# Kernel optimization log

Measured on AMD Instinct MI355X. Metric: run time of the kernel, lower is better.

The kernel has to match this reference:

```python
import jax, jax.numpy as jnp
from jax import lax
import numpy as np

D_MODEL = 1024
BATCH = 1
SEQ = 16384
DEPTH = 4
DEC_BATCH = 32
DEC_SEQ = 16
PAST_LEN = 4096

CHUNK = 64
N_META = 16
Q_BLOCK = 128
EPS = 1e-6
F32 = jnp.float32

MLA_HEADS = 8
QK_NOPE = 64
QK_ROPE = 32
V_HEAD = 64
Q_LORA = 384
KV_LORA = 256
ROPE_THETA = 10000.0
MLA_SCALE = (QK_NOPE + QK_ROPE) ** -0.5
MLA_WIDTH = MLA_HEADS * V_HEAD

GDN_HEADS = 4
GDN_DK = 128
GDN_DV = 128
CONV_W = 4
GDN_WIDTH = GDN_HEADS * GDN_DV
GDN_QKV = GDN_HEADS * (2 * GDN_DK + GDN_DV)

MIX_WIDTH = MLA_WIDTH + GDN_WIDTH
D_FF = -(-8 * D_MODEL // (3 * 256)) * 256

OFF_KV = Q_LORA
OFF_PE = OFF_KV + KV_LORA
OFF_QKV = OFF_PE + QK_ROPE
OFF_Z = OFF_QKV + GDN_QKV
OFF_B = OFF_Z + GDN_WIDTH
OFF_A = OFF_B + GDN_HEADS
IN_WIDTH = OFF_A + GDN_HEADS
IN_OFFSETS = (OFF_KV, OFF_PE, OFF_QKV, OFF_Z, OFF_B, OFF_A)


def rmsnorm(x, w):
    xf = x.astype(F32)
    y = xf * lax.rsqrt(jnp.mean(xf * xf, axis=-1, keepdims=True) + EPS)
    return (y * w.astype(F32)).astype(x.dtype)


def l2norm(x):
    xf = x.astype(F32)
    return xf * lax.rsqrt(jnp.sum(xf * xf, axis=-1, keepdims=True) + EPS)


def rope(x, pos):
    half = QK_ROPE // 2
    inv = ROPE_THETA ** (-jnp.arange(half, dtype=F32) / half)
    ang = pos[:, None] * inv[None, :]
    c = jnp.cos(ang)[None, :, None, :]
    s = jnp.sin(ang)[None, :, None, :]
    xf = x.astype(F32)
    x1, x2 = xf[..., :half], xf[..., half:]
    return jnp.concatenate([x1 * c - x2 * s, x1 * s + x2 * c], axis=-1).astype(x.dtype)


def causal_conv(xpad, w):
    L = xpad.shape[1] - (CONV_W - 1)
    y = xpad[:, 0:L] * w[0]
    for i in range(1, CONV_W):
        y = y + xpad[:, i:i + L] * w[i]
    return jax.nn.silu(y)


def mixer_front(x, pre_w, w_in_l, q_norm_l, kv_norm_l, w_uq_l):
    B, L, _ = x.shape
    xn = rmsnorm(x, pre_w)
    c_q, c_kv, k_rope, qkv, z, b, a = jnp.split(xn @ w_in_l, IN_OFFSETS, axis=-1)
    q = (rmsnorm(c_q, q_norm_l) @ w_uq_l).reshape(B, L, MLA_HEADS, QK_NOPE + QK_ROPE)
    return q, rmsnorm(c_kv, kv_norm_l), k_rope, qkv, z, b, a


def mla_prompt(q, c_kv, k_rope, w_uk_l, w_uv_l, pos, cid):
    B, L = q.shape[:2]
    q_pe = rope(q[..., QK_NOPE:], pos)
    k_pe = rope(k_rope[:, :, None, :], pos)
    k_nope = jnp.einsum('blc,chd->blhd', c_kv, w_uk_l)
    v = jnp.einsum('blc,chd->blhd', c_kv, w_uv_l)
    qf = jnp.concatenate([q[..., :QK_NOPE], q_pe], axis=-1)
    kf = jnp.concatenate([k_nope, jnp.broadcast_to(k_pe, (B, L, MLA_HEADS, QK_ROPE))], axis=-1)
    s_m = jnp.einsum('bqhd,bkhd->bhqk', qf[:, :N_META], kf[:, :N_META]).astype(F32) * MLA_SCALE
    o_m = jnp.einsum('bhqk,bkhd->bqhd', jax.nn.softmax(s_m, axis=-1).astype(v.dtype), v[:, :N_META])
    nq = (L - N_META) // Q_BLOCK
    qb = qf[:, N_META:].reshape(B, nq, Q_BLOCK, MLA_HEADS, QK_NOPE + QK_ROPE).transpose(1, 0, 2, 3, 4)
    qcid = cid[N_META:].reshape(nq, Q_BLOCK)

    def attend(args):
        qblk, qc = args
        s = jnp.einsum('bqhd,bkhd->bhqk', qblk, kf).astype(F32) * MLA_SCALE
        s = jnp.where((cid[None, :] <= qc[:, None])[None, None], s, -jnp.inf)
        p = jax.nn.softmax(s, axis=-1).astype(v.dtype)
        return jnp.einsum('bhqk,bkhd->bqhd', p, v)

    o_f = lax.map(attend, (qb, qcid))
    o_f = o_f.transpose(1, 0, 2, 3, 4).reshape(B, L - N_META, MLA_HEADS, V_HEAD)
    return jnp.concatenate([o_m, o_f], axis=1), k_pe[:, :, 0]


def mla_sample(q, c_kv, k_rope, cache_lat, cache_pe, w_uk_l, w_uv_l, pos):
    q_pe = rope(q[..., QK_NOPE:], pos)
    k_pe = rope(k_rope[:, :, None, :], pos)[:, :, 0]
    cache_lat = cache_lat.astype(c_kv.dtype)
    cache_pe = cache_pe.astype(k_pe.dtype)
    q_lat = jnp.einsum('bthd,chd->bthc', q[..., :QK_NOPE], w_uk_l)
    s_past = jnp.einsum('bthc,bsc->bhts', q_lat, cache_lat) + jnp.einsum('bthr,bsr->bhts', q_pe, cache_pe)
    s_new = jnp.einsum('bthc,bsc->bhts', q_lat, c_kv) + jnp.einsum('bthr,bsr->bhts', q_pe, k_pe)
    s = jnp.concatenate([s_past, s_new], axis=-1).astype(F32) * MLA_SCALE
    p = jax.nn.softmax(s, axis=-1).astype(c_kv.dtype)
    P = cache_lat.shape[1]
    o_lat = jnp.einsum('bhts,bsc->bthc', p[..., :P], cache_lat) + jnp.einsum('bhts,bsc->bthc', p[..., P:], c_kv)
    return jnp.einsum('bthc,chd->bthd', o_lat, w_uv_l), k_pe


def gdn_prepare(u, b, a, a_log_l, dt_bias_l):
    B, L, _ = u.shape
    q, k, v = jnp.split(u.astype(F32), [GDN_HEADS * GDN_DK, 2 * GDN_HEADS * GDN_DK], axis=-1)
    q = l2norm(q.reshape(B, L, GDN_HEADS, GDN_DK)) * (GDN_DK ** -0.5)
    k = l2norm(k.reshape(B, L, GDN_HEADS, GDN_DK))
    v = v.reshape(B, L, GDN_HEADS, GDN_DV)
    beta = jax.nn.sigmoid(b.astype(F32))
    g = -jnp.exp(a_log_l.astype(F32)) * jax.nn.softplus(a.astype(F32) + dt_bias_l.astype(F32))
    return q, k, v, g, beta


def gdn_chunked(q, k, v, g, beta, s0, chunk):
    B, L, H, DK = q.shape
    N = L // chunk
    blk = lambda t: t.reshape((B, N, chunk) + t.shape[2:]).transpose((1, 0, 3, 2) + tuple(range(4, t.ndim + 1)))
    q, k, v, g, beta = blk(q), blk(k), blk(v), blk(g), blk(beta)
    gc = jnp.cumsum(g, axis=-1)
    tri = jnp.tril(jnp.ones((chunk, chunk), bool))
    strict = jnp.tril(jnp.ones((chunk, chunk), bool), k=-1)
    decay = jnp.exp(jnp.where(tri, gc[..., :, None] - gc[..., None, :], -jnp.inf))
    kk = jnp.einsum('nbhid,nbhjd->nbhij', k, k)
    m = jnp.where(strict, beta[..., :, None] * kk * decay, 0.0)
    eye = jnp.eye(chunk, dtype=F32)
    t_mat = lax.linalg.triangular_solve(eye + m, jnp.broadcast_to(eye, m.shape), left_side=True, lower=True)
    u = jnp.einsum('nbhij,nbhjd->nbhid', t_mat, v * beta[..., None])
    w = jnp.einsum('nbhij,nbhjd->nbhid', t_mat, k * (beta * jnp.exp(gc))[..., None])
    qk = jnp.einsum('nbhid,nbhjd->nbhij', q, k) * decay
    qg = q * jnp.exp(gc)[..., None]
    kd = k * jnp.exp(gc[..., -1:] - gc)[..., None]
    glast = jnp.exp(gc[..., -1])

    def step(S, xs):
        u_c, w_c, qk_c, qg_c, kd_c, gl_c = xs
        v_new = u_c - jnp.einsum('bhcd,bhde->bhce', w_c, S)
        o = jnp.einsum('bhcd,bhde->bhce', qg_c, S) + jnp.einsum('bhij,bhje->bhie', qk_c, v_new)
        S = S * gl_c[..., None, None] + jnp.einsum('bhcd,bhce->bhde', kd_c, v_new)
        return S, o

    S, o = lax.scan(step, s0, (u, w, qk, qg, kd, glast))
    o = o.transpose(1, 0, 3, 2, 4).reshape(B, L, H, o.shape[-1])
    return o, S


def gdn_output(o, z, norm_l):
    B, L = o.shape[:2]
    zf = z.astype(F32).reshape(B, L, GDN_HEADS, GDN_DV)
    return (rmsnorm(o, norm_l) * jax.nn.silu(zf)).reshape(B, L, GDN_WIDTH)


def mixer_back(x, o_mla, o_gdn, w_o_l, post_mix_l, pre_ffn_l, w_gate_l, w_up_l, w_down_l, post_ffn_l):
    B, L, _ = x.shape
    mix = jnp.concatenate([o_mla.reshape(B, L, MLA_WIDTH).astype(x.dtype), o_gdn.astype(x.dtype)], axis=-1)
    h = x + rmsnorm(mix @ w_o_l, post_mix_l)
    hn = rmsnorm(h, pre_ffn_l)
    f = (jax.nn.silu(hn @ w_gate_l) * (hn @ w_up_l)) @ w_down_l
    return h + rmsnorm(f, post_ffn_l)


def setup_inputs(seed: int = 0) -> dict:
    key = jax.random.key(seed)
    k = jax.random.split(key, 32)
    nrm = lambda i, shape, scale: jax.random.normal(k[i], shape, F32) * scale
    gain = lambda i, shape: 1.0 + 0.02 * jax.random.normal(k[i], shape, F32)
    dt = jnp.exp(jax.random.uniform(k[14], (DEPTH, GDN_HEADS), F32, np.log(1e-3), np.log(1e-1)))
    return {
        'x_prompt': nrm(0, (BATCH, SEQ, D_MODEL), 1.0),
        'x_sample': nrm(1, (DEC_BATCH, DEC_SEQ, D_MODEL), 1.0),
        'cache_mla_latent': nrm(2, (DEPTH, DEC_BATCH, PAST_LEN, KV_LORA), 1.0),
        'cache_mla_krope': nrm(3, (DEPTH, DEC_BATCH, PAST_LEN, QK_ROPE), 1.0),
        'state_gdn': nrm(4, (DEPTH, DEC_BATCH, GDN_HEADS, GDN_DK, GDN_DV), 0.1),
        'state_gdn_conv': nrm(5, (DEPTH, DEC_BATCH, CONV_W - 1, GDN_QKV), 1.0),
        'meta_tokens': nrm(6, (N_META, D_MODEL), 1.0),
        'pre_mix_norm': gain(7, (DEPTH, D_MODEL)),
        'w_in': nrm(8, (DEPTH, D_MODEL, IN_WIDTH), D_MODEL ** -0.5),
        'q_norm': gain(9, (DEPTH, Q_LORA)),
        'kv_norm': gain(10, (DEPTH, KV_LORA)),
        'w_uq': nrm(11, (DEPTH, Q_LORA, MLA_HEADS * (QK_NOPE + QK_ROPE)), Q_LORA ** -0.5),
        'w_uk': nrm(12, (DEPTH, KV_LORA, MLA_HEADS, QK_NOPE), KV_LORA ** -0.5),
        'w_uv': nrm(13, (DEPTH, KV_LORA, MLA_HEADS, V_HEAD), KV_LORA ** -0.5),
        'conv_w': nrm(15, (DEPTH, CONV_W, GDN_QKV), CONV_W ** -0.5),
        'a_log': jnp.log(jax.random.uniform(k[16], (DEPTH, GDN_HEADS), F32, 1.0, 16.0)),
        'dt_bias': jnp.log(jnp.expm1(dt)),
        'gdn_norm': gain(17, (DEPTH, GDN_DV)),
        'w_o': nrm(18, (DEPTH, MIX_WIDTH, D_MODEL), MIX_WIDTH ** -0.5),
        'post_mix_norm': gain(19, (DEPTH, D_MODEL)),
        'pre_ffn_norm': gain(20, (DEPTH, D_MODEL)),
        'w_gate': nrm(21, (DEPTH, D_MODEL, D_FF), D_MODEL ** -0.5),
        'w_up': nrm(22, (DEPTH, D_MODEL, D_FF), D_MODEL ** -0.5),
        'w_down': nrm(23, (DEPTH, D_FF, D_MODEL), D_FF ** -0.5),
        'post_ffn_norm': gain(24, (DEPTH, D_MODEL)),
    }


def reference(x_prompt, x_sample, cache_mla_latent, cache_mla_krope, state_gdn, state_gdn_conv,
              meta_tokens, pre_mix_norm, w_in, q_norm, kv_norm, w_uq, w_uk, w_uv,
              conv_w, a_log, dt_bias, gdn_norm, w_o, post_mix_norm,
              pre_ffn_norm, w_gate, w_up, w_down, post_ffn_norm):
    B = x_prompt.shape[0]
    T = x_sample.shape[1]
    xp = jnp.concatenate([jnp.broadcast_to(meta_tokens.astype(x_prompt.dtype)[None], (B, N_META, D_MODEL)), x_prompt], axis=1)
    L = xp.shape[1]
    idx = jnp.arange(L)
    cid = jnp.where(idx < N_META, -1, (idx - N_META) // CHUNK)
    pos_p = idx.astype(F32)
    pos_s = (N_META + PAST_LEN + jnp.arange(T)).astype(F32)
    gpad = (-N_META) % CHUNK
# ... rest of the reference not shown
```

## Files before the change

kernel.hip:

```cpp
#include <hip/hip_runtime.h>
#include <hip/hip_cooperative_groups.h>
#include <cstdio>
namespace cg = cooperative_groups;

#ifndef ONE_LAUNCH
#define ONE_LAUNCH 1
#endif
#ifndef PROBE_MASK
#define PROBE_MASK 0
#endif
#ifndef PROBE_FLAGS
#define PROBE_FLAGS 0
#endif

#define DI __device__ __forceinline__
typedef unsigned short ushort_t;
typedef short bf16x8 __attribute__((ext_vector_type(8)));
typedef short s16x4 __attribute__((ext_vector_type(4)));
typedef float f32x16 __attribute__((ext_vector_type(16)));
typedef float f32x2v __attribute__((ext_vector_type(2)));
typedef __bf16 bf16x2v __attribute__((ext_vector_type(2)));
typedef unsigned u32x4 __attribute__((ext_vector_type(4)));
#define MFMA(a, b, c) __builtin_amdgcn_mfma_f32_32x32x16_bf16((a), (b), (c), 0, 0, 0)

// ... 353 lines not shown
    if (rm < T_O) { tconv_tile(P.w_o + (size_t)l * 1024 * 1024, 1024, 1024, Wl + E_WT_O, 1024, 3, Wl + E_WT_OS, rm / 16, rm % 16, smem); continue; }
    rm -= T_O;
    if (rm < T_G) { tconv_tile(P.w_gate + (size_t)l * 1024 * DFF, 1024, DFF, Wl + E_WT_GU, 1024, 1, nullptr, rm / 44, rm % 44, smem); continue; }
    rm -= T_G;
    if (rm < T_U) { tconv_tile(P.w_up + (size_t)l * 1024 * DFF, 1024, DFF, Wl + E_WT_GU, 1024, 2, nullptr, rm / 44, rm % 44, smem); continue; }
    rm -= T_U;
    tconv_tile(P.w_down + (size_t)l * DFF * 1024, DFF, 1024, Wl + E_WT_DOWN, DFF, 0, nullptr, rm / 16, rm % 16, smem);
  }
  const int gt = blockIdx.x * 256 + tid, gs = gridDim.x * 256;
  for (int l = 0; l < 4; ++l) {
    ushort_t* Wl = W + (size_t)l * E_WL;
    for (int i = gt; i < 384 * 768; i += gs) Wl[E_WUQ_BF + i] = f2bf(P.w_uq[(size_t)l * 384 * 768 + i]);
    for (int i = gt; i < 256 * 512; i += gs) { Wl[E_WUK_BF + i] = f2bf(P.w_uk[(size_t)l * 256 * 512 + i]); Wl[E_WUV_BF + i] = f2bf(P.w_uv[(size_t)l * 256 * 512 + i]); }
  }
  float* X = (float*)(P.ws + O_X);
  ushort_t* XN = (ushort_t*)(P.ws + O_XN);
  const int lane = tid & 63, gw = blockIdx.x * 4 + (tid >> 6), nw = gridDim.x * 4;
  for (int row = gw; row < MTOT; row += nw) {
    const bool valid = row_valid(row);
    const float* src = nullptr;
    if (valid) {
      if (row >= SOFF) src = P.x_sample + (size_t)(row - SOFF) * 1024;
      else if (row < POFF + 16) src = P.meta + (size_t)(row - POFF) * 1024;
      else src = P.x_prompt + (size_t)(row - POFF - 16) * 1024;
    }
    float v[16];
#pragma unroll
    for (int j = 0; j < 4; ++j) {
      float4 t = valid ? *(const float4*)(src + 4 * lane + 256 * j) : make_float4(0.f, 0.f, 0.f, 0.f);
      v[4 * j] = t.x; v[4 * j + 1] = t.y; v[4 * j + 2] = t.z; v[4 * j + 3] = t.w;
    }
    norm_store_row(v, X + (size_t)row * 1024, XN + (size_t)row * 1024, P.pre_mix, lane, valid);
  }
}

DI void phase_prep1(const Params& P, char* smem) {
  ushort_t* W = (ushort_t*)(P.ws + O_W);
  for (int t = blockIdx.x; t < 4 * 176; t += gridDim.x) {
    const int l = t / 176; int rm = t % 176;
    ushort_t* Wl = W + (size_t)l * E_WL;
    if (rm < 48) {
      const int hd = rm / 6, mt = (rm % 6) / 3, nt = rm % 3;
      gemm_tile(Wl + E_WUK_BF + hd * 64, 512, Wl + E_WUQ_BF + hd * 96, 768, 64, mt * 128, nt * 128, smem,
                EpiBF16{Wl + E_WABS + (size_t)hd * 256 * 384, 384, 1.f});
    } else {
      rm -= 48;
      const int hd = rm / 16, mt = (rm % 16) / 2, nt = rm % 2;
      gemm_tile(Wl + E_WT_O + hd * 64, 1024, Wl + E_WUV_BF + hd * 64, 512, 64, mt * 128, nt * 128, smem,
                EpiBF16{Wl + E_WT_OS + hd * 256, 2560, 1.f});
    }
  }
}

DI void phase_rowpass(const Params& P, int l) {
  const ushort_t* PROJ = (const ushort_t*)(P.ws + O_PROJ);
  ushort_t* CQN = (ushort_t*)(P.ws + O_CQN); ushort_t* CKV = (ushort_t*)(P.ws + O_CKV); ushort_t* KPE = (ushort_t*)(P.ws + O_KPE);
  ushort_t* KF = (ushort_t*)(P.ws + O_KF);
  float* GQ = (float*)(P.ws + O_GQ); float* GK = (float*)(P.ws + O_GK); float* GV = (float*)(P.ws + O_GV);
  float* GB = (float*)(P.ws + O_GB); float* GG = (float*)(P.ws + O_GG);
  const int tid = get_tid(), lane = tid & 63, gw = blockIdx.x * 4 + (tid >> 6), nw = gridDim.x * 4;
  const float* cw = P.conv_w + (size_t)l * 4 * 1536;
  for (int row = gw; row < MTOT; row += nw) {
    const ushort_t* pr = PROJ + (size_t)row * INP;
    const bool isP = row < SOFF, valid = row_valid(row);
    const int tok = row - POFF, sb = (row - SOFF) >> 4, st = (row - SOFF) & 15;
    const float pos = row_pos(row);
    {
      float v[6], ss = 0.f;
#pragma unroll
      for (int j = 0; j < 6; ++j) { v[j] = bf2f(pr[lane + 64 * j]); ss += v[j] * v[j]; }
      ss = wave_sum(ss);
      const float rstd = rsqrtf(ss * (1.f / 384.f) + EPS);
#pragma unroll
      for (int j = 0; j < 6; ++j) CQN[(size_t)row * 384 + lane + 64 * j] = f2bf(v[j] * rstd * P.q_norm[l * 384 + lane + 64 * j]);
    }
    {
      float v[4], ss = 0.f;
#pragma unroll
      for (int j = 0; j < 4; ++j) { v[j] = bf2f(pr[OFF_KV + lane + 64 * j]); ss += v[j] * v[j]; }
      ss = wave_sum(ss);
      const float rstd = rsqrtf(ss * (1.f / 256.f) + EPS);
      float* olat = nullptr;
      if (valid) olat = isP ? P.out + OUT_PLAT + ((size_t)l * LTOK + tok) * 256 : P.out + OUT_SLAT + (((size_t)l * 32 + sb) * 16 + st) * 256;
#pragma unroll
      for (int j = 0; j < 4; ++j) {
        const float o = v[j] * rstd * P.kv_norm[l * 256 + lane + 64 * j];
        CKV[(size_t)row * 256 + lane + 64 * j] = f2bf(o);
        if (valid) olat[lane + 64 * j] = o;
      }
    }
    {
      const float x = bf2f(pr[OFF_PE + (lane & 31)]);
      const float pt = __shfl_xor(x, 16, 64);
      float sn, cs; sincosf(pos * rope_inv(lane & 15), &sn, &cs);
      const float o = ((lane & 31) < 16) ? (x * cs - pt * sn) : (pt * sn + x * cs);
      if (lane < 32) {
        const ushort_t ob = f2bf(o);
        KPE[(size_t)row * 32 + lane] = ob;
        if (valid) {
          if (isP) P.out[OUT_PPE + ((size_t)l * LTOK + tok) * 32 + lane] = o;
          else P.out[OUT_SPE + (((size_t)l * 32 + sb) * 16 + st) * 32 + lane] = o;
        }
        if (isP) {
#pragma unroll
          for (int hh = 0; hh < 8; ++hh) KF[(size_t)row * 768 + hh * 96 + 64 + lane] = ob;
        }
      }
    }
    {
      const float* cs = P.state_conv + ((size_t)l * 32 + (isP ? 0 : sb)) * 3 * 1536;
#pragma unroll 4
      for (int s = 0; s < 12; ++s) {
        float u2[2];
#pragma unroll
        for (int e = 0; e < 2; ++e) {
          const int ch = s * 128 + e * 64 + lane;
          float y = 0.f;
          if (valid) {
            const float x0 = bf2f(pr[OFF_QKV + ch]);
            float xm1, xm2, xm3;
            if (isP) {
              xm1 = bf2f(pr[OFF_QKV + ch - INP]); xm2 = bf2f(pr[OFF_QKV + ch - 2 * INP]); xm3 = bf2f(pr[OFF_QKV + ch - 3 * INP]);
              if (row >= PEND - 3) P.out[OUT_PCONV + ((size_t)l * 3 + (row - (PEND - 3))) * 1536 + ch] = x0;
            } else {
              xm1 = (st >= 1) ? bf2f(pr[OFF_QKV + ch - INP]) : cs[(size_t)(2 + st) * 1536 + ch];
              xm2 = (st >= 2) ? bf2f(pr[OFF_QKV + ch - 2 * INP]) : cs[(size_t)(1 + st) * 1536 + ch];
              xm3 = (st >= 3) ? bf2f(pr[OFF_QKV + ch - 3 * INP]) : cs[(size_t)(st) * 1536 + ch];
              if (st >= 13) P.out[OUT_SCONV + (((size_t)l * 32 + sb) * 3 + (st - 13)) * 1536 + ch] = x0;
            }
            y = cw[3 * 1536 + ch] * x0 + cw[2 * 1536 + ch] * xm1 + cw[1 * 1536 + ch] * xm2 + cw[ch] * xm3;
          }
          u2[e] = siluf(y);
        }
        const float a = u2[0], b = u2[1];
        if (s < 8) {
          const float ss = wave_sum(a * a + b * b);
          float sc = rsqrtf(ss + EPS);
          if (s < 4) sc *= 0.08838834764831845f;
          float* dst = (s < 4 ? GQ : GK) + (size_t)row * 512 + (s & 3) * 128;
          dst[lane] = a * sc; dst[lane + 64] = b * sc;
        } else {
          float* dst = GV + (size_t)row * 512 + (s - 8) * 128;
          dst[lane] = a; dst[lane + 64] = b;
        }
      }
    }
    if (lane < 4) {
      float beta = 0.f, g = 0.f;
      if (valid) {
        const float bb = bf2f(pr[OFF_B + lane]), aa = bf2f(pr[OFF_A + lane]) + P.dt_bias[l * 4 + lane];
        beta = 1.f / (1.f + expf(-bb));
        const float sp = aa > 20.f ? aa : log1pf(expf(aa));
        g = -expf(P.a_log[l * 4 + lane]) * sp;
      }
      GB[(size_t)row * 4 + lane] = beta; GG[(size_t)row * 4 + lane] = g;
    }
  }
}

DI void gdn_prep(const Params& P, int item, char* smem) {
  const float* GQ = (const float*)(P.ws + O_GQ); const float* GK = (const float*)(P.ws + O_GK); const float* GV = (const float*)(P.ws + O_GV);
  const float* GB = (const float*)(P.ws + O_GB); const float* GG = (const float*)(P.ws + O_GG);
  float* UT = (float*)(P.ws + O_UT) + (size_t)item * 8192;
  ushort_t* WN = (ushort_t*)(P.ws + O_WN) + (size_t)item * 8192;
  ushort_t* QG = (ushort_t*)(P.ws + O_QG) + (size_t)item * 8192;
  ushort_t* AN = (ushort_t*)(P.ws + O_AN) + (size_t)item * 16384;
  float* BN = (float*)(P.ws + O_BN) + (size_t)item * 16384;
  ushort_t* WTs = (ushort_t*)smem;
  ushort_t* UTs = WTs + 128 * 72;
  ushort_t* KDTs = (ushort_t*)(smem + 53248);
  ushort_t* QKM = (ushort_t*)(P.ws + O_QKM) + (size_t)item * 4096;
  float* GL = (float*)(P.ws + O_GL);
  ushort_t* Ks = (ushort_t*)smem;
  ushort_t* Qs = Ks + 64 * 136;
  float* Ms = (float*)(smem + 34816);
  float* gcs = (float*)(smem + 52224);
  float* bts = gcs + 64;
  float* egs = bts + 64;
  const int tid = get_tid(), lane = tid & 63, wave = tid >> 6, r = lane & 31, h = lane >> 5;
  const int n = item >> 2, hd = item & 3, row0 = 64 * n;
  __syncthreads();
  if (wave == 0) {
    float x = GG[(size_t)(row0 + lane) * 4 + hd];
    const float bt = GB[(size_t)(row0 + lane) * 4 + hd];
#pragma unroll
    for (int d = 1; d < 64; d <<= 1) { float y = __shfl_up(x, d, 64); if (lane >= d) x += y; }
    gcs[lane] = x; bts[lane] = bt; egs[lane] = expf(x);
    if (lane == 63) GL[item] = expf(x);
  }
#pragma unroll
  for (int i = 0; i < 8; ++i) {
    const int idx = tid + 256 * i, row = idx >> 5, c4 = (idx & 31) * 4;
    const float4 kv = *(const float4*)(GK + (size_t)(row0 + row) * 512 + hd * 128 + c4);
    const float4 qv = *(const float4*)(GQ + (size_t)(row0 + row) * 512 + hd * 128 + c4);
    *(uint2*)(Ks + row * 136 + c4) = make_uint2(pk2(kv.x, kv.y), pk2(kv.z, kv.w));
    *(uint2*)(Qs + row * 136 + c4) = make_uint2(pk2(qv.x, qv.y), pk2(qv.z, qv.w));
  }
  __syncthreads();
  {
    const int bi = wave >> 1, bj = wave & 1;
    f32x16 kk = zero16(), qk = zero16();
#pragma unroll
    for (int s = 0; s < 8; ++s) {
      const bf16x8 bfr = *(const bf16x8*)(Ks + (32 * bj + r) * 136 + 16 * s + 8 * h);
// ... 248 lines not shown
  for (int cb = 0; cb < 2; ++cb)
#pragma unroll
    for (int g = 0; g < 4; ++g) {
      const float4 t = *(const float4*)(UTg + (size_t)item * 8192 + (dv0 + r) * 64 + 32 * cb + 8 * g + 4 * h);
      vn[cb][4 * g] = t.x; vn[cb][4 * g + 1] = t.y; vn[cb][4 * g + 2] = t.z; vn[cb][4 * g + 3] = t.w;
    }
  bf16x8 Sp[4][2];
#pragma unroll
  for (int b = 0; b < 4; ++b)
#pragma unroll
    for (int sx = 0; sx < 2; ++sx) Sp[b][sx] = __builtin_bit_cast(bf16x8, SPK[((((size_t)item * 4 + wave) * 4 + b) * 2 + sx) * 64 + lane]);
  __syncthreads();
#pragma unroll
  for (int cb = 0; cb < 2; ++cb)
#pragma unroll
    for (int b = 0; b < 4; ++b)
#pragma unroll
      for (int sx = 0; sx < 2; ++sx) vn[cb] = MFMA(fragP(WNs + (32 * cb + r) * 136 + 32 * b + 16 * sx, h), Sp[b][sx], vn[cb]);
  bf16x8 Vp[2][2];
  Vp[0][0] = pack8<0>(vn[0]); Vp[0][1] = pack8<1>(vn[0]); Vp[1][0] = pack8<0>(vn[1]); Vp[1][1] = pack8<1>(vn[1]);
  f32x16 o[2];
#pragma unroll
  for (int cb = 0; cb < 2; ++cb) {
    o[cb] = zero16();
#pragma unroll
    for (int b = 0; b < 4; ++b)
#pragma unroll
      for (int sx = 0; sx < 2; ++sx) o[cb] = MFMA(fragP(QGs + (32 * cb + r) * 136 + 32 * b + 16 * sx, h), Sp[b][sx], o[cb]);
#pragma unroll
    for (int cb2 = 0; cb2 <= cb; ++cb2)
#pragma unroll
      for (int sx = 0; sx < 2; ++sx) o[cb] = MFMA(fragP(QKs + (32 * cb + r) * 72 + 32 * cb2 + 16 * sx, h), Vp[cb2][sx], o[cb]);
  }
  __syncthreads();
#pragma unroll
  for (int cb = 0; cb < 2; ++cb)
#pragma unroll
    for (int i = 0; i < 16; ++i) Os[(32 * cb + crow(i, h)) * 132 + dv0 + r] = o[cb][i];
  __syncthreads();
  const float gw0 = P.gdn_norm[l * 128 + lane], gw1 = P.gdn_norm[l * 128 + 64 + lane];
#pragma unroll 4
  for (int rr = 0; rr < 16; ++rr) {
    const int c = 16 * wave + rr, row = 64 * n + c;
    const float o0 = Os[c * 132 + lane], o1 = Os[c * 132 + 64 + lane];
    const float z0 = bf2f(PROJ[(size_t)row * INP + OFF_Z + hd * 128 + lane]), z1 = bf2f(PROJ[(size_t)row * INP + OFF_Z + hd * 128 + 64 + lane]);
    const float ss = wave_sum(o0 * o0 + o1 * o1);
    const float rstd = rsqrtf(ss * (1.f / 128.f) + EPS);
    MIX[(size_t)row * 1024 + 512 + hd * 128 + lane] = f2bf(o0 * rstd * gw0 * siluf(z0));
    MIX[(size_t)row * 1024 + 512 + hd * 128 + 64 + lane] = f2bf(o1 * rstd * gw1 * siluf(z1));
  }
}

template <int NDB>
DI void softmax_pv(f32x16 (&st)[2], f32x16 (&o)[NDB], float& m, float& l, const ushort_t* Vs, int vpitch, int vcol0, int lane) {
  const int h = lane >> 5, i16 = lane & 15, q = i16 >> 2, p = i16 & 3, blk = (lane >> 4) & 1;
  float mt = st[0][0];
#pragma unroll
  for (int kb = 0; kb < 2; ++kb)
#pragma unroll
    for (int i = 0; i < 16; ++i) mt = fmaxf(mt, st[kb][i]);
  mt = swap_max(mt);
  const float mn = fmaxf(m, mt);
  const float alpha = __builtin_amdgcn_exp2f(m - mn);
  m = mn;
  float ls = 0.f;
#pragma unroll
  for (int kb = 0; kb < 2; ++kb)
#pragma unroll
    for (int i = 0; i < 16; ++i) { const float pv = __builtin_amdgcn_exp2f(st[kb][i] - mn); st[kb][i] = pv; ls += pv; }
  l = l * alpha + ls;
#pragma unroll
  for (int db = 0; db < NDB; ++db)
#pragma unroll
    for (int i = 0; i < 16; ++i) o[db][i] *= alpha;
  const ushort_t* vb = Vs + (4 * h + q) * vpitch + vcol0 + 16 * blk + 4 * p;
  __builtin_amdgcn_s_setprio(1);
#pragma unroll
  for (int kb = 0; kb < 2; ++kb) {
    const bf16x8 p0 = pack8<0>(st[kb]);
    const bf16x8 p1 = pack8<1>(st[kb]);
#pragma unroll
    for (int db = 0; db < NDB; ++db) {
      const ushort_t* v0 = vb + (32 * kb) * vpitch + 32 * db;
      o[db] = MFMA(cat8(vtr(v0), vtr(v0 + 8 * vpitch)), p0, o[db]);
      o[db] = MFMA(cat8(vtr(v0 + 16 * vpitch), vtr(v0 + 24 * vpitch)), p1, o[db]);
    }
  }
  __builtin_amdgcn_s_setprio(0);
}

DI void attn_prompt(const Params& P, int qt, int head, char* smem) {
  const ushort_t* QF = (const ushort_t*)(P.ws + O_QF); const ushort_t* KF = (const ushort_t*)(P.ws + O_KF);
  const ushort_t* VV = (const ushort_t*)(P.ws + O_VV); ushort_t* MIX = (ushort_t*)(P.ws + O_MIX);
  constexpr int KP = 104, VP = 72;
  ushort_t* Kb = (ushort_t*)smem;
  ushort_t* Vb = Kb + 2 * 64 * KP;
  const int tid = get_tid(), lane = tid & 63, wave = tid >> 6, r = lane & 31, h = lane >> 5;
  const int qrow = 128 * qt + 32 * wave + r;
  const int cq = 2 * qt + (wave >> 1);
  const int ntile = 2 * qt + 2;
  bf16x8 qf[6];
#pragma unroll
  for (int s = 0; s < 6; ++s) qf[s] = *(const bf16x8*)(QF + (size_t)qrow * 768 + head * 96 + 16 * s + 8 * h);
  f32x16 o[2]; o[0] = zero16(); o[1] = zero16();
  float m = -1e30f, l = 0.f;
  u32x4 rk0, rk1, rk2, rv0, rv1;
  u32x4 sk0, sk1, sk2, sv0, sv1;
  const int kr0 = tid / 12, kc0 = tid % 12, kr1 = (tid + 256) / 12, kc1 = (tid + 256) % 12, kr2 = (tid + 512) / 12, kc2 = (tid + 512) % 12;
  const int vr0 = tid >> 3, vc0 = tid & 7, vr1 = (tid + 256) >> 3;
  const ushort_t* kg0 = KF + (size_t)kr0 * 768 + head * 96 + kc0 * 8;
  const ushort_t* kg1 = KF + (size_t)kr1 * 768 + head * 96 + kc1 * 8;
  const ushort_t* kg2 = KF + (size_t)kr2 * 768 + head * 96 + kc2 * 8;
  const ushort_t* vg0 = VV + (size_t)vr0 * 512 + head * 64 + vc0 * 8;
  const ushort_t* vg1 = VV + (size_t)vr1 * 512 + head * 64 + vc0 * 8;
#define ATT_GLOAD0(kt) { const size_t ko = (size_t)(kt) * 64 * 768, vo = (size_t)(kt) * 64 * 512; \
    rk0 = *(const u32x4*)(kg0 + ko); rk1 = *(const u32x4*)(kg1 + ko); rk2 = *(const u32x4*)(kg2 + ko); rv0 = *(const u32x4*)(vg0 + vo); rv1 = *(const u32x4*)(vg1 + vo); }
#define ATT_GLOAD1(kt) { const size_t ko = (size_t)(kt) * 64 * 768, vo = (size_t)(kt) * 64 * 512; \
    sk0 = *(const u32x4*)(kg0 + ko); sk1 = *(const u32x4*)(kg1 + ko); sk2 = *(const u32x4*)(kg2 + ko); sv0 = *(const u32x4*)(vg0 + vo); sv1 = *(const u32x4*)(vg1 + vo); }
#define ATT_LSTORE0(buf) { ushort_t* kd = Kb + (buf) * 64 * KP; ushort_t* vd = Vb + (buf) * 64 * VP; \
    *(u32x4*)(kd + kr0 * KP + kc0 * 8) = rk0; *(u32x4*)(kd + kr1 * KP + kc1 * 8) = rk1; *(u32x4*)(kd + kr2 * KP + kc2 * 8) = rk2; \
    *(u32x4*)(vd + vr0 * VP + vc0 * 8) = rv0; *(u32x4*)(vd + vr1 * VP + vc0 * 8) = rv1; }
#define ATT_LSTORE1(buf) { ushort_t* kd = Kb + (buf) * 64 * KP; ushort_t* vd = Vb + (buf) * 64 * VP; \
    *(u32x4*)(kd + kr0 * KP + kc0 * 8) = sk0; *(u32x4*)(kd + kr1 * KP + kc1 * 8) = sk1; *(u32x4*)(kd + kr2 * KP + kc2 * 8) = sk2; \
    *(u32x4*)(vd + vr0 * VP + vc0 * 8) = sv0; *(u32x4*)(vd + vr1 * VP + vc0 * 8) = sv1; }
#define ATT_COMPUTE(kt, buf) if ((kt) <= cq) { \
      const ushort_t* Ks = Kb + (buf) * 64 * KP; \
      f32x16 st[2]; st[0] = zero16(); st[1] = zero16(); \
      __builtin_amdgcn_s_setprio(1); \
      _Pragma("unroll") for (int s = 0; s < 6; ++s) { \
        _Pragma("unroll") for (int kb = 0; kb < 2; ++kb) st[kb] = MFMA(*(const bf16x8*)(Ks + (32 * kb + r) * KP + 16 * s + 8 * h), qf[s], st[kb]); } \
      __builtin_amdgcn_s_setprio(0); \
      if ((kt) == 0) { \
        _Pragma("unroll") for (int kb = 0; kb < 2; ++kb) \
          _Pragma("unroll") for (int i = 0; i < 16; ++i) if (32 * kb + crow(i, h) < POFF) st[kb][i] = -1e30f; } \
      softmax_pv<2>(st, o, m, l, Vb + (buf) * 64 * VP, VP, 0, lane); }
  __syncthreads();
  ATT_GLOAD0(0);
  ATT_GLOAD1(1);
  ATT_LSTORE0(0);
  const int lastt = ntile - 1;
  ATT_GLOAD0(min(2, lastt));
  __syncthreads();
  for (int kt = 0; kt < ntile; kt += 2) {
    ATT_COMPUTE(kt, 0);
    ATT_LSTORE1(1);
    ATT_GLOAD1(min(kt + 3, lastt));
    __syncthreads();
    ATT_COMPUTE(kt + 1, 1);
    ATT_LSTORE0(0);
    ATT_GLOAD0(min(kt + 4, lastt));
    __syncthreads();
  }
#undef ATT_GLOAD0
#undef ATT_GLOAD1
#undef ATT_LSTORE0
#undef ATT_LSTORE1
#undef ATT_COMPUTE
  const float inv = 1.f / swap_sum(l);
#pragma unroll
  for (int db = 0; db < 2; ++db)
#pragma unroll
    for (int g = 0; g < 4; ++g)
      *(uint2*)(MIX + (size_t)qrow * 1024 + head * 64 + 32 * db + 8 * g + 4 * h) =
          make_uint2(pk2(o[db][4 * g] * inv, o[db][4 * g + 1] * inv), pk2(o[db][4 * g + 2] * inv, o[db][4 * g + 3] * inv));
}

DI void attn_sample(const Params& P, int l, int b, int sp, int hg, char* smem) {
  const ushort_t* QF = (const ushort_t*)(P.ws + O_QF); const ushort_t* QL = (const ushort_t*)(P.ws + O_QL);
  const ushort_t* CKV = (const ushort_t*)(P.ws + O_CKV); const ushort_t* KPE = (const ushort_t*)(P.ws + O_KPE);
  float* PO = (float*)(P.ws + O_PO); float* PML = (float*)(P.ws + O_PML);
  constexpr int KP = 296;
  ushort_t* Qs = (ushort_t*)smem;
  ushort_t* Kt = Qs + 64 * KP;
  const int tid = get_tid(), lane = tid & 63, wave = tid >> 6, r = lane & 31, h = lane >> 5;
  const int qb = wave & 1, dvh = wave >> 1;
  __syncthreads();
#pragma unroll
  for (int i = 0; i < 9; ++i) {
    const int c = tid + 256 * i, q = c / 36, cc = c % 36;
    const int hh = q >> 4, tok = q & 15, head = 4 * hg + hh, srow = 16 * b + tok;
    uint4 v;
    if (cc < 32) v = *(const uint4*)(QL + (size_t)srow * 2048 + head * 256 + cc * 8);
    else v = *(const uint4*)(QF + (size_t)(SOFF + srow) * 768 + head * 96 + 64 + (cc - 32) * 8);
    *(uint4*)(Qs + q * KP + cc * 8) = v;
  }
  f32x16 o[4]; o[0] = zero16(); o[1] = zero16(); o[2] = zero16(); o[3] = zero16();
  float m = -1e30f, lsum = 0.f;
  const int nt = (sp == 7) ? 9 : 8;
  const float* clat = P.cache_lat + (((size_t)l * 32 + b) * PAST + (size_t)sp * 512) * 256;
  const float* cpe = P.cache_pe + (((size_t)l * 32 + b) * PAST + (size_t)sp * 512) * 32;
  for (int ti = 0; ti < nt; ++ti) {
    __syncthreads();
    if (ti < 8) {
      const float* lat = clat + (size_t)ti * 64 * 256;
#pragma unroll
      for (int bt = 0; bt < 2; ++bt) {
        float4 t[8];
#pragma unroll
        for (int i = 0; i < 8; ++i) t[i] = *(const float4*)(lat + (size_t)(tid + 256 * (8 * bt + i)) * 4);
#pragma unroll
        for (int i = 0; i < 8; ++i) {
          const int c = tid + 256 * (8 * bt + i), row = c >> 6, c4 = (c & 63) * 4;
          *(uint2*)(Kt + row * KP + c4) = make_uint2(pk2(t[i].x, t[i].y), pk2(t[i].z, t[i].w));
        }
      }
      const float* pe = cpe + (size_t)ti * 64 * 32;
#pragma unroll
      for (int i = 0; i < 2; ++i) {
        const int c = tid + 256 * i, row = c >> 3, c4 = (c & 7) * 4;
        const float4 t = *(const float4*)(pe + (size_t)c * 4);
        *(uint2*)(Kt + row * KP + 256 + c4) = make_uint2(pk2(t.x, t.y), pk2(t.z, t.w));
      }
    } else {
#pragma unroll
      for (int i = 0; i < 9; ++i) {
        const int c = tid + 256 * i, row = c / 36, cc = c % 36;
        uint4 v = make_uint4(0u, 0u, 0u, 0u);
        if (row < 16) {
          if (cc < 32) v = *(const uint4*)(CKV + (size_t)(SOFF + 16 * b + row) * 256 + cc * 8);
          else v = *(const uint4*)(KPE + (size_t)(SOFF + 16 * b + row) * 32 + (cc - 32) * 8);
        }
        *(uint4*)(Kt + row * KP + cc * 8) = v;
      }
    }
    __syncthreads();
    f32x16 st[2]; st[0] = zero16(); st[1] = zero16();
#pragma unroll
    for (int s = 0; s < 18; ++s) {
      const bf16x8 qv = *(const bf16x8*)(Qs + (32 * qb + r) * KP + 16 * s + 8 * h);
#pragma unroll
      for (int kb = 0; kb < 2; ++kb) st[kb] = MFMA(*(const bf16x8*)(Kt + (32 * kb + r) * KP + 16 * s + 8 * h), qv, st[kb]);
    }
    if (ti == 8) {
#pragma unroll
      for (int kb = 0; kb < 2; ++kb)
#pragma unroll
        for (int i = 0; i < 16; ++i) if (32 * kb + crow(i, h) >= 16) st[kb][i] = -1e30f;
    }
    softmax_pv<4>(st, o, m, lsum, Kt, KP, 128 * dvh, lane);
  }
  const float lt = swap_sum(lsum);
  const int gq = 64 * hg + 32 * qb + r;
  const size_t pbase = ((size_t)(b * 8 + sp) * 128 + gq);
  if (dvh == 0 && h == 0) { PML[pbase * 2] = m; PML[pbase * 2 + 1] = lt; }
#pragma unroll
  for (int db = 0; db < 4; ++db)
#pragma unroll
    for (int g = 0; g < 4; ++g)
      *(float4*)(PO + pbase * 256 + 128 * dvh + 32 * db + 8 * g + 4 * h) = make_float4(o[db][4 * g], o[db][4 * g + 1], o[db][4 * g + 2], o[db][4 * g + 3]);
}


DI bool tile_swz(int t, int MT, int NT, int& mt, int& nt) {
  const int G = gridDim.x, b = blockIdx.x;
  int u = t;
  if ((G & 7) == 0) u = (t / G) * G + (b & 7) * (G >> 3) + (b >> 3);
  if (u >= MT * NT) return false;
  const int full = (NT >> 3) * MT * 8;
  if (u < full) { const int g = u / (MT * 8), rem = u % (MT * 8); mt = rem >> 3; nt = g * 8 + (rem & 7); }
  else { const int rem = u - full, w = NT & 7; mt = rem / w; nt = (NT >> 3) * 8 + rem % w; }
  return true;
}
DI int round_up_grid(int n) { const int G = gridDim.x; return ((n + G - 1) / G) * G; }

DI void phase_g1(const Params& P, int l, char* smem) {
  const ushort_t* Wl = (const ushort_t*)(P.ws + O_W) + (size_t)l * E_WL;
  for (int t = blockIdx.x; t < round_up_grid(133 * 11); t += gridDim.x) {
    int mt, nt; if (!tile_swz(t, 133, 11, mt, nt)) continue;
    gemm_tile_w((const ushort_t*)(P.ws + O_XN), 1024, Wl + E_WT_IN, 1024, 1024, mt * 128, nt * 256, smem, EpiBF16{(ushort_t*)(P.ws + O_PROJ), INP, 1.f});
  }
}

DI void phase_mid(const Params& P, int l, char* smem) {
  const ushort_t* Wl = (const ushort_t*)(P.ws + O_W) + (size_t)l * E_WL;
  const ushort_t* CQN = (const ushort_t*)(P.ws + O_CQN);
  constexpr int N_G2 = 133 * 6, N_G2S = 4 * 16, N_G3 = 129 * 8, N_PREP = NITEM, N_GS = 128;
  constexpr int TOT = N_G2 + N_G2S + N_G3 + N_PREP + N_GS;
  for (int t0 = blockIdx.x; t0 < TOT; t0 += gridDim.x) {
    int t = t0;
    if (t < N_PREP) { gdn_prep(P, t, smem); continue; }
    t -= N_PREP;
    if (t < N_GS) { gdn_sample(P, l, t, smem); continue; }
    t -= N_GS;
    if (t < N_G3) { gemm_tile((const ushort_t*)(P.ws + O_CKV), 256, Wl + E_WT_UKV, 256, 256, (t / 8) * 128, (t % 8) * 128, smem, EpiKV{(ushort_t*)(P.ws + O_KF), (ushort_t*)(P.ws + O_VV)}); continue; }
    t -= N_G3;
    if (t < N_G2) { gemm_tile(CQN, 384, Wl + E_WT_UQ, 384, 384, (t / 6) * 128, (t % 6) * 128, smem, EpiQ{(ushort_t*)(P.ws + O_QF)}); continue; }
    t -= N_G2;
    gemm_tile(CQN, 384, Wl + E_WABS, 384, 384, SOFF + (t / 16) * 128, (t % 16) * 128, smem, EpiBF16{(ushort_t*)(P.ws + O_QL) - (size_t)SOFF * 2048, 2048, QSCALE});
  }
}

DI void phase_mix(const Params& P, int l, char* smem, int flags) {
// ... 274 lines not shown
```

Measured before the change: 8.606 ms.

## Vectorize row-pass loads and restructure prompt attention softmax with lazy rescaling

The row pass now hoists conv weights and norm scales into registers, loads each row's bf16 projection data as packed 32-bit pairs, and writes outputs with float2 and packed stores instead of scalar accesses. Prompt attention prefetches K fragments and V transposes into registers before the MFMA loops, and seeds the score accumulator with the negated running max. It also switches to a lazy online softmax that rescales only when the tile max exceeds the running max by a threshold. Decode attention keeps the old softmax and loads the cache in smaller batches to lower register pressure. These changes raise register use in the row pass, and the lazy rescale depends on the scores already being in exp2 scale and staying bounded.

Result: faster. 7.817 ms (-9.2%).

```diff
diff --git a/kernel.hip b/kernel.hip
--- a/kernel.hip
+++ b/kernel.hip
@@ -429,48 +429,89 @@
   }
 }
 
+DI float bflo(unsigned u) { return __uint_as_float(u << 16); }
+DI float bfhi(unsigned u) { return __uint_as_float(u & 0xffff0000u); }
+DI unsigned ld32(const ushort_t* p) { return *(const unsigned*)p; }
 DI void phase_rowpass(const Params& P, int l) {
-  const ushort_t* PROJ = (const ushort_t*)(P.ws + O_PROJ);
+  const ushort_t* __restrict__ PROJ = (const ushort_t*)(P.ws + O_PROJ);
   ushort_t* CQN = (ushort_t*)(P.ws + O_CQN); ushort_t* CKV = (ushort_t*)(P.ws + O_CKV); ushort_t* KPE = (ushort_t*)(P.ws + O_KPE);
   ushort_t* KF = (ushort_t*)(P.ws + O_KF);
   float* GQ = (float*)(P.ws + O_GQ); float* GK = (float*)(P.ws + O_GK); float* GV = (float*)(P.ws + O_GV);
   float* GB = (float*)(P.ws + O_GB); float* GG = (float*)(P.ws + O_GG);
   const int tid = get_tid(), lane = tid & 63, gw = blockIdx.x * 4 + (tid >> 6), nw = gridDim.x * 4;
   const float* cw = P.conv_w + (size_t)l * 4 * 1536;
+  float2 w[12][4];
+#pragma unroll
+  for (int s = 0; s < 12; ++s)
+#pragma unroll
+    for (int k = 0; k < 4; ++k) w[s][k] = *(const float2*)(cw + k * 1536 + 128 * s + 2 * lane);
+  float2 qn[3], kn[2];
+#pragma unroll
+  for (int j = 0; j < 3; ++j) qn[j] = *(const float2*)(P.q_norm + l * 384 + 2 * lane + 128 * j);
+#pragma unroll
+  for (int j = 0; j < 2; ++j) kn[j] = *(const float2*)(P.kv_norm + l * 256 + 2 * lane + 128 * j);
   for (int row = gw; row < MTOT; row += nw) {
     const ushort_t* pr = PROJ + (size_t)row * INP;
     const bool isP = row < SOFF, valid = row_valid(row);
     const int tok = row - POFF, sb = (row - SOFF) >> 4, st = (row - SOFF) & 15;
     const float pos = row_pos(row);
+    unsigned t0[12], t1[12], t2[12], t3[12];
+    if (valid) {
+      const ushort_t* px = pr + OFF_QKV + 2 * lane;
+#pragma unroll
+      for (int s = 0; s < 12; ++s) t0[s] = ld32(px + 128 * s);
+      if (isP) {
+#pragma unroll
+        for (int s = 0; s < 12; ++s) { t1[s] = ld32(px - INP + 128 * s); t2[s] = ld32(px - 2 * INP + 128 * s); t3[s] = ld32(px - 3 * INP + 128 * s); }
+      } else {
+        const float* cs = P.state_conv + ((size_t)l * 32 + sb) * 3 * 1536 + 2 * lane;
+#pragma unroll
+        for (int s = 0; s < 12; ++s) {
+          if (st >= 1) t1[s] = ld32(px - INP + 128 * s); else { const float2 f = *(const float2*)(cs + (size_t)(2 + st) * 1536 + 128 * s); t1[s] = pk2(f.x, f.y); }
+          if (st >= 2) t2[s] = ld32(px - 2 * INP + 128 * s); else { const float2 f = *(const float2*)(cs + (size_t)(1 + st) * 1536 + 128 * s); t2[s] = pk2(f.x, f.y); }
+          if (st >= 3) t3[s] = ld32(px - 3 * INP + 128 * s); else { const float2 f = *(const float2*)(cs + (size_t)(st) * 1536 + 128 * s); t3[s] = pk2(f.x, f.y); }
+        }
+      }
+    } else {
+#pragma unroll
+      for (int s = 0; s < 12; ++s) { t0[s] = 0u; t1[s] = 0u; t2[s] = 0u; t3[s] = 0u; }
+    }
+    unsigned cq[3], ck[2];
+#pragma unroll
+    for (int j = 0; j < 3; ++j) cq[j] = ld32(pr + 2 * lane + 128 * j);
+#pragma unroll
+    for (int j = 0; j < 2; ++j) ck[j] = ld32(pr + OFF_KV + 2 * lane + 128 * j);
+    const float xr = bf2f(pr[OFF_PE + (lane & 31)]);
+    const float bbv = bf2f(pr[OFF_B + (lane & 3)]), aav = bf2f(pr[OFF_A + (lane & 3)]);
     {
-      float v[6], ss = 0.f;
-#pragma unroll
-      for (int j = 0; j < 6; ++j) { v[j] = bf2f(pr[lane + 64 * j]); ss += v[j] * v[j]; }
+      float ss = 0.f;
+#pragma unroll
+      for (int j = 0; j < 3; ++j) { const float a = bflo(cq[j]), b = bfhi(cq[j]); ss += a * a + b * b; }
       ss = wave_sum(ss);
       const float rstd = rsqrtf(ss * (1.f / 384.f) + EPS);
 #pragma unroll
-      for (int j = 0; j < 6; ++j) CQN[(size_t)row * 384 + lane + 64 * j] = f2bf(v[j] * rstd * P.q_norm[l * 384 + lane + 64 * j]);
+      for (int j = 0; j < 3; ++j)
+        *(unsigned*)(CQN + (size_t)row * 384 + 2 * lane + 128 * j) = pk2(bflo(cq[j]) * rstd * qn[j].x, bfhi(cq[j]) * rstd * qn[j].y);
     }
     {
-      float v[4], ss = 0.f;
-#pragma unroll
-      for (int j = 0; j < 4; ++j) { v[j] = bf2f(pr[OFF_KV + lane + 64 * j]); ss += v[j] * v[j]; }
+      float ss = 0.f;
+#pragma unroll
+      for (int j = 0; j < 2; ++j) { const float a = bflo(ck[j]), b = bfhi(ck[j]); ss += a * a + b * b; }
       ss = wave_sum(ss);
       const float rstd = rsqrtf(ss * (1.f / 256.f) + EPS);
       float* olat = nullptr;
       if (valid) olat = isP ? P.out + OUT_PLAT + ((size_t)l * LTOK + tok) * 256 : P.out + OUT_SLAT + (((size_t)l * 32 + sb) * 16 + st) * 256;
 #pragma unroll
-      for (int j = 0; j < 4; ++j) {
-        const float o = v[j] * rstd * P.kv_norm[l * 256 + lane + 64 * j];
-        CKV[(size_t)row * 256 + lane + 64 * j] = f2bf(o);
-        if (valid) olat[lane + 64 * j] = o;
+      for (int j = 0; j < 2; ++j) {
+        const float o0 = bflo(ck[j]) * rstd * kn[j].x, o1 = bfhi(ck[j]) * rstd * kn[j].y;
+        *(unsigned*)(CKV + (size_t)row * 256 + 2 * lane + 128 * j) = pk2(o0, o1);
+        if (valid) *(float2*)(olat + 2 * lane + 128 * j) = make_float2(o0, o1);
       }
     }
     {
-      const float x = bf2f(pr[OFF_PE + (lane & 31)]);
-      const float pt = __shfl_xor(x, 16, 64);
+      const float pt = __shfl_xor(xr, 16, 64);
       float sn, cs; sincosf(pos * rope_inv(lane & 15), &sn, &cs);
-      const float o = ((lane & 31) < 16) ? (x * cs - pt * sn) : (pt * sn + x * cs);
+      const float o = ((lane & 31) < 16) ? (xr * cs - pt * sn) : (pt * sn + xr * cs);
       if (lane < 32) {
         const ushort_t ob = f2bf(o);
         KPE[(size_t)row * 32 + lane] = ob;
@@ -485,48 +526,34 @@
       }
     }
     {
-      const float* cs = P.state_conv + ((size_t)l * 32 + (isP ? 0 : sb)) * 3 * 1536;
-#pragma unroll 4
+      float* cso = nullptr;
+      if (valid) {
+        if (isP) { if (row >= PEND - 3) cso = P.out + OUT_PCONV + ((size_t)l * 3 + (row - (PEND - 3))) * 1536; }
+        else if (st >= 13) cso = P.out + OUT_SCONV + (((size_t)l * 32 + sb) * 3 + (st - 13)) * 1536;
+      }
+#pragma unroll
       for (int s = 0; s < 12; ++s) {
-        float u2[2];
-#pragma unroll
-        for (int e = 0; e < 2; ++e) {
-          const int ch = s * 128 + e * 64 + lane;
-          float y = 0.f;
-          if (valid) {
-            const float x0 = bf2f(pr[OFF_QKV + ch]);
-            float xm1, xm2, xm3;
-            if (isP) {
-              xm1 = bf2f(pr[OFF_QKV + ch - INP]); xm2 = bf2f(pr[OFF_QKV + ch - 2 * INP]); xm3 = bf2f(pr[OFF_QKV + ch - 3 * INP]);
-              if (row >= PEND - 3) P.out[OUT_PCONV + ((size_t)l * 3 + (row - (PEND - 3))) * 1536 + ch] = x0;
-            } else {
-              xm1 = (st >= 1) ? bf2f(pr[OFF_QKV + ch - INP]) : cs[(size_t)(2 + st) * 1536 + ch];
-              xm2 = (st >= 2) ? bf2f(pr[OFF_QKV + ch - 2 * INP]) : cs[(size_t)(1 + st) * 1536 + ch];
-              xm3 = (st >= 3) ? bf2f(pr[OFF_QKV + ch - 3 * INP]) : cs[(size_t)(st) * 1536 + ch];
-              if (st >= 13) P.out[OUT_SCONV + (((size_t)l * 32 + sb) * 3 + (st - 13)) * 1536 + ch] = x0;
-            }
-            y = cw[3 * 1536 + ch] * x0 + cw[2 * 1536 + ch] * xm1 + cw[1 * 1536 + ch] * xm2 + cw[ch] * xm3;
-          }
-          u2[e] = siluf(y);
-        }
-        const float a = u2[0], b = u2[1];
+        const float x0a = bflo(t0[s]), x0b = bfhi(t0[s]);
+        if (cso) *(float2*)(cso + 128 * s + 2 * lane) = make_float2(x0a, x0b);
+        const float ya = w[s][3].x * x0a + w[s][2].x * bflo(t1[s]) + w[s][1].x * bflo(t2[s]) + w[s][0].x * bflo(t3[s]);
+        const float yb = w[s][3].y * x0b + w[s][2].y * bfhi(t1[s]) + w[s][1].y * bfhi(t2[s]) + w[s][0].y * bfhi(t3[s]);
+        const float a = siluf(ya), b = siluf(yb);
         if (s < 8) {
           const float ss = wave_sum(a * a + b * b);
           float sc = rsqrtf(ss + EPS);
           if (s < 4) sc *= 0.08838834764831845f;
-          float* dst = (s < 4 ? GQ : GK) + (size_t)row * 512 + (s & 3) * 128;
-          dst[lane] = a * sc; dst[lane + 64] = b * sc;
+          float* dst = (s < 4 ? GQ : GK) + (size_t)row * 512 + (s & 3) * 128 + 2 * lane;
+          *(float2*)dst = make_float2(a * sc, b * sc);
         } else {
-          float* dst = GV + (size_t)row * 512 + (s - 8) * 128;
-          dst[lane] = a; dst[lane + 64] = b;
+          *(float2*)(GV + (size_t)row * 512 + (s - 8) * 128 + 2 * lane) = make_float2(a, b);
         }
       }
     }
     if (lane < 4) {
       float beta = 0.f, g = 0.f;
       if (valid) {
-        const float bb = bf2f(pr[OFF_B + lane]), aa = bf2f(pr[OFF_A + lane]) + P.dt_bias[l * 4 + lane];
-        beta = 1.f / (1.f + expf(-bb));
+        const float aa = aav + P.dt_bias[l * 4 + lane];
+        beta = 1.f / (1.f + expf(-bbv));
         const float sp = aa > 20.f ? aa : log1pf(expf(aa));
         g = -expf(P.a_log[l * 4 + lane]) * sp;
       }
@@ -881,7 +908,62 @@
 }
 
 template <int NDB>
-DI void softmax_pv(f32x16 (&st)[2], f32x16 (&o)[NDB], float& m, float& l, const ushort_t* Vs, int vpitch, int vcol0, int lane) {
+DI void softmax_pv(f32x16 (&st)[2], f32x16 (&o)[NDB], float& m, float& l, f32x16& negm, bool first, const ushort_t* Vs, int vpitch, int vcol0, int lane) {
+  const int h = lane >> 5, i16 = lane & 15, q = i16 >> 2, p = i16 & 3, blk = (lane >> 4) & 1;
+  const ushort_t* vb = Vs + (4 * h + q) * vpitch + vcol0 + 16 * blk + 4 * p;
+  s16x4 vf[2][NDB][4];
+#pragma unroll
+  for (int kb = 0; kb < 2; ++kb)
+#pragma unroll
+    for (int db = 0; db < NDB; ++db)
+#pragma unroll
+      for (int j = 0; j < 4; ++j) vf[kb][db][j] = vtr(vb + (32 * kb + 8 * j) * vpitch + 32 * db);
+  __builtin_amdgcn_sched_barrier(0);
+  float mt = st[0][0];
+#pragma unroll
+  for (int kb = 0; kb < 2; ++kb)
+#pragma unroll
+    for (int i = 0; i < 16; ++i) mt = fmaxf(mt, st[kb][i]);
+  mt = swap_max(mt);
+  if (__builtin_amdgcn_ballot_w64(first || (mt > 8.f)) != 0ull) {
+    const float d = first ? mt : fmaxf(mt, 0.f);
+    const float alpha = first ? 1.f : __builtin_amdgcn_exp2f(-d);
+    m += d;
+    l *= alpha;
+#pragma unroll
+    for (int db = 0; db < NDB; ++db)
+#pragma unroll
+      for (int i = 0; i < 16; ++i) o[db][i] *= alpha;
+#pragma unroll
+    for (int kb = 0; kb < 2; ++kb)
+#pragma unroll
+      for (int i = 0; i < 16; ++i) st[kb][i] -= d;
+    const float nm = -m;
+#pragma unroll
+    for (int i = 0; i < 16; ++i) negm[i] = nm;
+  }
+  float ls = 0.f;
+#pragma unroll
+  for (int kb = 0; kb < 2; ++kb)
+#pragma unroll
+    for (int i = 0; i < 16; ++i) { const float pv = __builtin_amdgcn_exp2f(st[kb][i]); st[kb][i] = pv; ls += pv; }
+  l += ls;
+  __builtin_amdgcn_s_setprio(1);
+#pragma unroll
+  for (int kb = 0; kb < 2; ++kb) {
+    const bf16x8 p0 = pack8<0>(st[kb]);
+    const bf16x8 p1 = pack8<1>(st[kb]);
+#pragma unroll
+    for (int db = 0; db < NDB; ++db) {
+      o[db] = MFMA(cat8(vf[kb][db][0], vf[kb][db][1]), p0, o[db]);
+      o[db] = MFMA(cat8(vf[kb][db][2], vf[kb][db][3]), p1, o[db]);
+    }
+  }
+  __builtin_amdgcn_s_setprio(0);
+}
+
+template <int NDB>
+DI void softmax_pv_simple(f32x16 (&st)[2], f32x16 (&o)[NDB], float& m, float& l, const ushort_t* Vs, int vpitch, int vcol0, int lane) {
   const int h = lane >> 5, i16 = lane & 15, q = i16 >> 2, p = i16 & 3, blk = (lane >> 4) & 1;
   float mt = st[0][0];
 #pragma unroll
@@ -903,7 +985,6 @@
 #pragma unroll
     for (int i = 0; i < 16; ++i) o[db][i] *= alpha;
   const ushort_t* vb = Vs + (4 * h + q) * vpitch + vcol0 + 16 * blk + 4 * p;
-  __builtin_amdgcn_s_setprio(1);
 #pragma unroll
   for (int kb = 0; kb < 2; ++kb) {
     const bf16x8 p0 = pack8<0>(st[kb]);
@@ -915,7 +996,6 @@
       o[db] = MFMA(cat8(vtr(v0 + 16 * vpitch), vtr(v0 + 24 * vpitch)), p1, o[db]);
     }
   }
-  __builtin_amdgcn_s_setprio(0);
 }
 
 DI void attn_prompt(const Params& P, int qt, int head, char* smem) {
@@ -932,7 +1012,8 @@
 #pragma unroll
   for (int s = 0; s < 6; ++s) qf[s] = *(const bf16x8*)(QF + (size_t)qrow * 768 + head * 96 + 16 * s + 8 * h);
   f32x16 o[2]; o[0] = zero16(); o[1] = zero16();
-  float m = -1e30f, l = 0.f;
+  float m = 0.f, l = 0.f;
+  f32x16 negm = zero16();
   u32x4 rk0, rk1, rk2, rv0, rv1;
   u32x4 sk0, sk1, sk2, sv0, sv1;
   const int kr0 = tid / 12, kc0 = tid % 12, kr1 = (tid + 256) / 12, kc1 = (tid + 256) % 12, kr2 = (tid + 512) / 12, kc2 = (tid + 512) % 12;
@@ -954,15 +1035,19 @@
     *(u32x4*)(vd + vr0 * VP + vc0 * 8) = sv0; *(u32x4*)(vd + vr1 * VP + vc0 * 8) = sv1; }
 #define ATT_COMPUTE(kt, buf) if ((kt) <= cq) { \
       const ushort_t* Ks = Kb + (buf) * 64 * KP; \
-      f32x16 st[2]; st[0] = zero16(); st[1] = zero16(); \
+      f32x16 st[2]; st[0] = negm; st[1] = negm; \
+      bf16x8 kf[12]; \
+      _Pragma("unroll") for (int s = 0; s < 6; ++s) { \
+        _Pragma("unroll") for (int kb = 0; kb < 2; ++kb) kf[2 * s + kb] = *(const bf16x8*)(Ks + (32 * kb + r) * KP + 16 * s + 8 * h); } \
+      __builtin_amdgcn_sched_barrier(0); \
       __builtin_amdgcn_s_setprio(1); \
       _Pragma("unroll") for (int s = 0; s < 6; ++s) { \
-        _Pragma("unroll") for (int kb = 0; kb < 2; ++kb) st[kb] = MFMA(*(const bf16x8*)(Ks + (32 * kb + r) * KP + 16 * s + 8 * h), qf[s], st[kb]); } \
+        _Pragma("unroll") for (int kb = 0; kb < 2; ++kb) st[kb] = MFMA(kf[2 * s + kb], qf[s], st[kb]); } \
       __builtin_amdgcn_s_setprio(0); \
       if ((kt) == 0) { \
         _Pragma("unroll") for (int kb = 0; kb < 2; ++kb) \
           _Pragma("unroll") for (int i = 0; i < 16; ++i) if (32 * kb + crow(i, h) < POFF) st[kb][i] = -1e30f; } \
-      softmax_pv<2>(st, o, m, l, Vb + (buf) * 64 * VP, VP, 0, lane); }
+      softmax_pv<2>(st, o, m, l, negm, (kt) == 0, Vb + (buf) * 64 * VP, VP, 0, lane); }
   __syncthreads();
   ATT_GLOAD0(0);
   ATT_GLOAD1(1);
@@ -1023,13 +1108,13 @@
     if (ti < 8) {
       const float* lat = clat + (size_t)ti * 64 * 256;
 #pragma unroll
-      for (int bt = 0; bt < 2; ++bt) {
-        float4 t[8];
-#pragma unroll
-        for (int i = 0; i < 8; ++i) t[i] = *(const float4*)(lat + (size_t)(tid + 256 * (8 * bt + i)) * 4);
-#pragma unroll
-        for (int i = 0; i < 8; ++i) {
-          const int c = tid + 256 * (8 * bt + i), row = c >> 6, c4 = (c & 63) * 4;
+      for (int bt = 0; bt < 4; ++bt) {
+        float4 t[4];
+#pragma unroll
+        for (int i = 0; i < 4; ++i) t[i] = *(const float4*)(lat + (size_t)(tid + 256 * (4 * bt + i)) * 4);
+#pragma unroll
+        for (int i = 0; i < 4; ++i) {
+          const int c = tid + 256 * (4 * bt + i), row = c >> 6, c4 = (c & 63) * 4;
           *(uint2*)(Kt + row * KP + c4) = make_uint2(pk2(t[i].x, t[i].y), pk2(t[i].z, t[i].w));
         }
       }
@@ -1066,7 +1151,7 @@
 #pragma unroll
         for (int i = 0; i < 16; ++i) if (32 * kb + crow(i, h) >= 16) st[kb][i] = -1e30f;
     }
-    softmax_pv<4>(st, o, m, lsum, Kt, KP, 128 * dvh, lane);
+    softmax_pv_simple<4>(st, o, m, lsum, Kt, KP, 128 * dvh, lane);
   }
   const float lt = swap_sum(lsum);
   const int gq = 64 * hg + 32 * qb + r;
```
